# Optimization experiments

Hardware: AMD Instinct MI355X
Metric: run time of the kernel (lower is better)

The kernel has to match this reference:

```python
"""Bidirectional hybrid encoder trunk: DEPTH post-norm (DeepNorm) layers.

Each layer: one combined input projection whose columns are split into three
parallel head groups (short gated convolution, multi-scale centred pooling,
2-D Fourier mixing), each group RMS-normalised, concatenated and sent through
one output projection; then x <- LN(alpha*x + mix). Channel mixer: gated MLP
with a centred depthwise width-3 convolution on the gate branch before GELU;
x <- LN(alpha*x + ffn).

Input  x: (BATCH, SEQ, D_MODEL) float32
Output  : (BATCH, SEQ, D_MODEL)
"""
import jax, jax.numpy as jnp
from jax import lax

D_MODEL = 2048
BATCH = 8
SEQ = 4096
DEPTH = 2

HEAD_DIM = 128
D_MIX = D_MODEL
CONV_WIDTH = D_MIX // 2
POOL_WIDTH = D_MIX // 4
FOURIER_WIDTH = D_MIX // 4
POOL_WINDOWS = (2, 4, 8, 16)
POOL_GROUP = POOL_WIDTH // len(POOL_WINDOWS)
FOURIER_HEADS = FOURIER_WIDTH // HEAD_DIM
IN_COLS = 3 * CONV_WIDTH + POOL_WIDTH + FOURIER_WIDTH
D_FF = ((8 * D_MODEL // 3 + 255) // 256) * 256
ALPHA = (2.0 * DEPTH) ** 0.25
BETA = (8.0 * DEPTH) ** -0.25
LN_EPS = 1e-5
RMS_EPS = 1e-6


def layer_norm(x, g, b):
    xf = x.astype(jnp.float32)
    mu = jnp.mean(xf, axis=-1, keepdims=True)
    var = jnp.mean(jnp.square(xf - mu), axis=-1, keepdims=True)
    return ((xf - mu) * lax.rsqrt(var + LN_EPS)).astype(x.dtype) * g + b


def rms_norm(x, g):
    xf = x.astype(jnp.float32)
    ms = jnp.mean(jnp.square(xf), axis=-1, keepdims=True)
    return (xf * lax.rsqrt(ms + RMS_EPS)).astype(x.dtype) * g


def dwconv3_centred(h, w, b=None):
    hp = jnp.pad(h, ((0, 0), (1, 1), (0, 0)))
    y = hp[:, :-2] * w[0] + hp[:, 1:-1] * w[1] + hp[:, 2:] * w[2]
    return y if b is None else y + b


def multiscale_pool(h):
    bsz, s, c = h.shape
    hf = h.astype(jnp.float32)
    cs = jnp.concatenate([jnp.zeros((bsz, 1, c), jnp.float32), lax.cumsum(hf, axis=1)], axis=1)
    pos = jnp.arange(s)
    outs = []
    for gi, w in enumerate(POOL_WINDOWS):
        half = w // 2
        cg = cs[:, :, gi * POOL_GROUP:(gi + 1) * POOL_GROUP]
        hi = jnp.pad(cg[:, half:], ((0, 0), (0, half), (0, 0)), mode="edge")[:, :s]
        lo = jnp.pad(cg[:, :s - half], ((0, 0), (half, 0), (0, 0)))
        count = (jnp.minimum(pos + half, s) - jnp.maximum(pos - half, 0)).astype(jnp.float32)[None, :, None]
        outs.append((hi - lo) / count)
    pooled = jnp.concatenate(outs, axis=-1)
    return (pooled - hf).astype(h.dtype)


def fourier_mix(h):
    bsz, s, _ = h.shape
    hf = h.astype(jnp.float32).reshape(bsz, s, FOURIER_HEADS, HEAD_DIM)
    f = jnp.fft.fftn(hf, axes=(1, 3), norm="ortho").real
    return f.astype(h.dtype)


def setup_inputs(seed: int = 0) -> dict:
    key = jax.random.key(seed)
    ks = jax.random.split(key, 24)
    f32 = jnp.float32
    nrm = lambda k, shape, scale: jax.random.normal(k, shape, f32) * scale
    gain = lambda k, shape: 1.0 + 0.05 * jax.random.normal(k, shape, f32)
    bias = lambda k, shape: 0.02 * jax.random.normal(k, shape, f32)
    return {
        "x": jax.random.normal(ks[0], (BATCH, SEQ, D_MODEL), f32),
        "ln_in_g": gain(ks[1], (D_MODEL,)),
        "ln_in_b": bias(ks[2], (D_MODEL,)),
        "w_in": nrm(ks[3], (DEPTH, D_MODEL, IN_COLS), D_MODEL ** -0.5),
        "conv_a": nrm(ks[4], (DEPTH, 3, CONV_WIDTH), 3.0 ** -0.5),
        "pool_w": nrm(ks[5], (DEPTH, len(POOL_WINDOWS), POOL_GROUP, POOL_GROUP), POOL_GROUP ** -0.5),
        "pool_scale": gain(ks[6], (DEPTH, POOL_WIDTH)),
        "fourier_w": nrm(ks[7], (DEPTH, FOURIER_HEADS, HEAD_DIM, HEAD_DIM), HEAD_DIM ** -0.5),
        "mix_norm_g": gain(ks[8], (DEPTH, D_MIX)),
        "w_out": nrm(ks[9], (DEPTH, D_MIX, D_MODEL), BETA * D_MIX ** -0.5),
        "ln1_g": gain(ks[10], (DEPTH, D_MODEL)),
        "ln1_b": bias(ks[11], (DEPTH, D_MODEL)),
        "w_gate": nrm(ks[12], (DEPTH, D_MODEL, D_FF), D_MODEL ** -0.5),
        "w_up": nrm(ks[13], (DEPTH, D_MODEL, D_FF), D_MODEL ** -0.5),
        "ffn_conv_w": nrm(ks[14], (DEPTH, 3, D_FF), 3.0 ** -0.5),
        "ffn_conv_b": bias(ks[15], (DEPTH, D_FF)),
        "w_down": nrm(ks[16], (DEPTH, D_FF, D_MODEL), BETA * D_FF ** -0.5),
        "ln2_g": gain(ks[17], (DEPTH, D_MODEL)),
        "ln2_b": bias(ks[18], (DEPTH, D_MODEL)),
    }


def reference(x, ln_in_g, ln_in_b, w_in, conv_a, pool_w, pool_scale, fourier_w, mix_norm_g,
              w_out, ln1_g, ln1_b, w_gate, w_up, ffn_conv_w, ffn_conv_b, w_down, ln2_g, ln2_b):
    bsz, s, _ = x.shape
    x = layer_norm(x, ln_in_g, ln_in_b)
    c0, c1, c2 = CONV_WIDTH, 2 * CONV_WIDTH, 3 * CONV_WIDTH
    c3 = c2 + POOL_WIDTH
    for l in range(DEPTH):
        z = jnp.einsum("bsd,dc->bsc", x, w_in[l])
        gate_b, gate_c, v = z[..., :c0], z[..., c0:c1], z[..., c1:c2]
        y_a = gate_b * dwconv3_centred(gate_c * v, conv_a[l])
        pdiff = multiscale_pool(z[..., c2:c3]).reshape(bsz, s, len(POOL_WINDOWS), POOL_GROUP)
        y_b = jnp.einsum("bsgc,gcd->bsgd", pdiff, pool_w[l]).reshape(bsz, s, POOL_WIDTH) * pool_scale[l]
        fr = fourier_mix(z[..., c3:])
        y_c = jnp.einsum("bshc,hcd->bshd", fr, fourier_w[l]).reshape(bsz, s, FOURIER_WIDTH)
        g = mix_norm_g[l]
        mixed = jnp.concatenate([
            rms_norm(y_a, g[:c0]),
            rms_norm(y_b, g[c0:c0 + POOL_WIDTH]),
            rms_norm(y_c, g[c0 + POOL_WIDTH:]),
        ], axis=-1)
        mix_out = jnp.einsum("bsc,cd->bsd", mixed, w_out[l])
        x = layer_norm(ALPHA * x + mix_out, ln1_g[l], ln1_b[l])
        hg = dwconv3_centred(jnp.einsum("bsd,df->bsf", x, w_gate[l]), ffn_conv_w[l], ffn_conv_b[l])
        hu = jnp.einsum("bsd,df->bsf", x, w_up[l])
        ffn_out = jnp.einsum("bsf,fd->bsd", jax.nn.gelu(hg, approximate=False) * hu, w_down[l])
        x = layer_norm(ALPHA * x + ffn_out, ln2_g[l], ln2_b[l])
    return x
```

## Files before the change

### kernel.hip

```cpp
#include <hip/hip_runtime.h>
#include <hip/hip_cooperative_groups.h>
#include <cstdio>
#include <cstdint>
namespace cg = cooperative_groups;

#define LAS __attribute__((address_space(3)))
typedef unsigned short bf16_t;
typedef short bf16x8 __attribute__((ext_vector_type(8)));
typedef short s16x4 __attribute__((ext_vector_type(4)));
typedef float f32x4 __attribute__((ext_vector_type(4)));
typedef float f32x2 __attribute__((ext_vector_type(2)));
typedef unsigned u32x4 __attribute__((ext_vector_type(4)));
typedef unsigned u32x2 __attribute__((ext_vector_type(2)));

constexpr int D = 2048, BATCH = 8, SEQ = 4096, DEPTH = 2, M = BATCH * SEQ;
constexpr int NZ = 4608;
constexpr int ZC_GB = 0, ZC_GC = 1024, ZC_V = 2048, ZC_POOL = 3072, ZC_FR = 3584, ZC_FI = 4096;
constexpr int DFF = 5632, NGU = 2 * DFF;
constexpr float ALPHA = 1.4142135623730951f;
constexpr float LN_EPS = 1e-5f, RMS_EPS = 1e-6f;

constexpr size_t MiB = 1u << 20;
constexpr size_t WS_WIN = 0;
constexpr size_t WS_WO = 36 * MiB;
constexpr size_t WS_WGU = 52 * MiB;
constexpr size_t WS_WD = 140 * MiB;
constexpr size_t WS_PW = 184 * MiB;
constexpr size_t WS_XB = 185 * MiB;
constexpr size_t WS_BIG = 313 * MiB;
constexpr size_t WS_Z = WS_BIG;
constexpr size_t WS_MIX = WS_BIG + 288 * MiB;
constexpr size_t WS_YP = WS_BIG + 416 * MiB;
constexpr size_t WS_END = WS_BIG + 704 * MiB;

#ifndef PHMASK
#define PHMASK 0xFFFF
#endif
#define PH(n) ((PHMASK >> (n)) & 1)
constexpr int LDS_BYTES = 155648;

__device__ __forceinline__ unsigned cvt_pk_bf16(float lo, float hi) { unsigned r; asm volatile("v_cvt_pk_bf16_f32 %0, %1, %2" : "=v"(r) : "v"(lo), "v"(hi)); return r; }
__device__ __forceinline__ bf16_t f2bf(float x) { return (bf16_t)(cvt_pk_bf16(x, 0.f) & 0xffffu); }
__device__ __forceinline__ float bf_lo(unsigned w) { return __uint_as_float(w << 16); }
__device__ __forceinline__ float bf_hi(unsigned w) { return __uint_as_float(w & 0xffff0000u); }
__device__ __forceinline__ float bf2f(bf16_t b) { return __uint_as_float(((unsigned)b) << 16); }
__device__ __forceinline__ void unpack8(const u32x4 w, float (&f)[8]) {
    f[0] = bf_lo(w.x); f[1] = bf_hi(w.x); f[2] = bf_lo(w.y); f[3] = bf_hi(w.y); f[4] = bf_lo(w.z); f[5] = bf_hi(w.z); f[6] = bf_lo(w.w); f[7] = bf_hi(w.w);
}
__device__ __forceinline__ int launder(int x) { asm volatile("" : "+v"(x)); return x; }
__device__ __forceinline__ float wave_sum(float v) {
#pragma unroll
    for (int o = 1; o < 64; o <<= 1) v += __shfl_xor(v, o);
    return v;
}

namespace pg8 {
constexpr int BM = 256, BK = 64, HALF = 128, HTB = HALF * BK * 2, STAGE_BYTES = 8 * HTB, NXCD = 8, WGM = 8;
__host__ __device__ __forceinline__ int lds_byte(int r, int c) { const int st = (r >> 4) * 2 + (c >> 5), rr = r & 15, cc = c & 31, ob = rr * 64 + cc * 2; return st * 1024 + (ob ^ (((ob >> 9) & 1) << 5)); }
__host__ __device__ __forceinline__ void stage_rc(int b, int& R, int& C) { const int st = b / 1024, sb = b % 1024, swz = sb ^ (((sb >> 9) & 1) << 5); R = (st >> 1) * 16 + swz / 64; C = (st & 1) * 32 + (swz % 64) / 2; }
__host__ __device__ __forceinline__ int perm32(int rho) { const int n = rho >> 4, i = rho & 15; return 8 * (i >> 2) + 4 * n + (i & 3); }

struct Unit { int pm, pn; };
struct Gemm { const bf16_t* A; const bf16_t* Bt; int M, N, K, lda; };

struct StaticOrder {
    int nM, nN, nwg, G, c;
    __device__ void init(int M_, int N_, int G_, int c_) { nM = M_ / BM; nN = N_ / BM; nwg = nM * nN; G = G_; c = c_; }
    __device__ bool next(int i, Unit& u) const {
        const long L = (long)i * G + c; if (L >= nwg) return false;
        int wgid = (int)L; { const int q = nwg / NXCD, r = nwg % NXCD, xcd = wgid % NXCD, off = wgid / NXCD; wgid = (xcd < r ? xcd * (q + 1) : r * (q + 1) + (xcd - r) * q) + off; }
        const int nig = WGM * nN, gid = wgid / nig, fm = gid * WGM, gsz = (nM - fm) < WGM ? (nM - fm) : WGM;
        u.pm = fm + ((wgid % nig) % gsz); u.pn = (wgid % nig) / gsz; return true;
    }
};

struct EpiBf16 {
    static constexpr bool PERM = true;
    bf16_t* O; int ldc;
    __device__ __forceinline__ void operator()(const f32x4 (&acc)[2][2][4][2], const Unit& u, int wr, int wc, int fr, int fq) const {
        const int row0 = u.pm * BM + wr * 64 + fr; const int col0 = u.pn * BM + wc * 32 + 8 * fq;
#pragma unroll
        for (int ai = 0; ai < 2; ++ai)
#pragma unroll
            for (int m = 0; m < 4; ++m) { bf16_t* rowp = O + (size_t)(row0 + ai * HALF + m * 16) * ldc + col0;
#pragma unroll
                for (int bj = 0; bj < 2; ++bj) { const f32x4 v0 = acc[ai][bj][m][0], v1 = acc[ai][bj][m][1];
                    u32x4 w; w.x = cvt_pk_bf16(v0[0], v0[1]); w.y = cvt_pk_bf16(v0[2], v0[3]); w.z = cvt_pk_bf16(v1[0], v1[1]); w.w = cvt_pk_bf16(v1[2], v1[3]);
                    *(u32x4*)(rowp + bj * HALF) = w; } }
    }
};
struct EpiRes {
    static constexpr bool PERM = false;
    float* X; int ldc; float alpha;
    __device__ __forceinline__ void operator()(const f32x4 (&acc)[2][2][4][2], const Unit& u, int wr, int wc, int fr, int fq) const {
        const int row0 = u.pm * BM + wr * 64 + fr, col0 = u.pn * BM + wc * 32 + 4 * fq;
#pragma unroll
        for (int ai = 0; ai < 2; ++ai)
#pragma unroll
            for (int m = 0; m < 4; ++m) { float* rowp = X + (size_t)(row0 + ai * HALF + m * 16) * ldc + col0;
#pragma unroll
                for (int bj = 0; bj < 2; ++bj)
#pragma unroll
                    for (int n = 0; n < 2; ++n) { f32x4* p = (f32x4*)(rowp + bj * HALF + n * 16); const f32x4 xv = *p; *p = xv * alpha + acc[ai][bj][m][n]; }
                asm volatile("" ::: "memory"); }
    }
};

template <class Epi, bool ALIGN_EPI>
__device__ __forceinline__ void gemm_phase(LAS unsigned char* lds, const Gemm g, const StaticOrder& S, const Epi& E) {
    const int tid = launder(threadIdx.x), wid = __builtin_amdgcn_readfirstlane(tid >> 6), lane = tid & 63, wr = wid >> 2, wc = wid & 3, fr = lane & 15, fq = lane >> 4;
    const int K = g.K, nt = K / BK, lda = g.lda;
    unsigned voffA[2], voffB[2];
#pragma unroll
    for (int i = 0; i < 2; ++i) { int R, C; stage_rc(tid * 16 + i * 8192, R, C); const int Rb = Epi::PERM ? ((R & ~31) + perm32(R & 31)) : R;
        voffA[i] = (unsigned)(R * lda + C) * 2u; voffB[i] = (unsigned)(Rb * K + C) * 2u; }
    const size_t kstep = (size_t)(BK * 2);
    const size_t hstepA = (size_t)HALF * lda * 2, hstepB = (size_t)HALF * K * 2;
    const size_t tstepA = 2 * hstepA, tstepB = 2 * hstepB;
    const unsigned ldsw = (unsigned)wid * 1024u;
    const int aoff = lds_byte(wr * 64 + fr, fq * 8), boff = lds_byte(wc * 32 + fr, fq * 8);
#define PG8_SA(b, h) (((b) * 2 + (h)) * HTB)
#define PG8_SB(b, h) ((4 + (b) * 2 + (h)) * HTB)
#define PG8_STAGE(bufoff, gbase, voff) do { _Pragma("unroll") for (int _i = 0; _i < 2; ++_i) \
        __builtin_amdgcn_global_load_lds((const unsigned*)((const char*)(gbase) + (voff)[_i]), (LAS unsigned*)(lds + (bufoff) + ldsw + _i * 8192), 16, 0, 0); } while (0)
#define PG8_LDA(dst, b, h) do { _Pragma("unroll") for (int m = 0; m < 4; ++m) _Pragma("unroll") for (int k = 0; k < 2; ++k) dst[m][k] = *(const LAS bf16x8*)(lds + PG8_SA(b, h) + aoff + m * 2048 + k * 1024); } while (0)
#define PG8_LDB(dst, b, h) do { _Pragma("unroll") for (int n = 0; n < 2; ++n) _Pragma("unroll") for (int k = 0; k < 2; ++k) dst[n][k] = *(const LAS bf16x8*)(lds + PG8_SB(b, h) + boff + n * 2048 + k * 1024); } while (0)
#define PG8_MMA(ai, bj, At, Bt) do { __builtin_amdgcn_s_setprio(1); _Pragma("unroll") for (int m = 0; m < 4; ++m) _Pragma("unroll") for (int n = 0; n < 2; ++n) _Pragma("unroll") for (int k = 0; k < 2; ++k) \
        acc[ai][bj][m][n] = __builtin_amdgcn_mfma_f32_16x16x32_bf16(Bt[n][k], At[m][k], acc[ai][bj][m][n], 0, 0, 0); __builtin_amdgcn_s_setprio(0); } while (0)
#define PG8_WAIT_V(n) asm volatile("s_waitcnt vmcnt(" #n ")" ::: "memory")
#define PG8_WAIT_L(n) asm volatile("s_waitcnt lgkmcnt(" #n ")" ::: "memory")
#define PG8_BAR __builtin_amdgcn_s_barrier()
#define PG8_SCHED __builtin_amdgcn_sched_barrier(0)
    Unit cur, nxt; int ui = 0;
    if (!S.next(0, cur)) return;
    f32x4 acc[2][2][4][2];
#pragma unroll
    for (int a = 0; a < 2; ++a)
#pragma unroll
        for (int b = 0; b < 2; ++b)
#pragma unroll
            for (int m = 0; m < 4; ++m)
#pragma unroll
                for (int n = 0; n < 2; ++n) acc[a][b][m][n] = (f32x4){0.f, 0.f, 0.f, 0.f};
    bf16x8 At[4][2], B0[2][2], B1[2][2];
    const char* cA = (const char*)g.A + (size_t)cur.pm * tstepA; const char* cB = (const char*)g.Bt + (size_t)cur.pn * tstepB;
    PG8_STAGE(PG8_SB(0, 0), cB, voffB); PG8_STAGE(PG8_SB(0, 1), cB + hstepB, voffB); PG8_STAGE(PG8_SA(0, 0), cA, voffA); PG8_STAGE(PG8_SA(0, 1), cA + hstepA, voffA);
    if (wr == 1) PG8_BAR;
    PG8_WAIT_V(2); PG8_BAR;
    PG8_STAGE(PG8_SB(1, 0), cB + kstep, voffB); PG8_STAGE(PG8_SA(1, 0), cA + kstep, voffA); PG8_STAGE(PG8_SB(1, 1), cB + hstepB + kstep, voffB);
    PG8_WAIT_V(6); PG8_BAR;
    for (;;) {
        const bool has_next = S.next(ui + 1, nxt);
        const char* nA = has_next ? (const char*)g.A + (size_t)nxt.pm * tstepA : cA; const char* nB = has_next ? (const char*)g.Bt + (size_t)nxt.pn * tstepB : cB;
        for (int t = 0; t < nt; t += 2) {
            const bool last = (t == nt - 2);
            const char* a1 = cA + (size_t)(t + 1) * kstep;
            const char* a2 = last ? nA : cA + (size_t)(t + 2) * kstep; const char* b2 = last ? nB : cB + (size_t)(t + 2) * kstep;
            const char* a3 = a2 + kstep; const char* b3 = b2 + kstep;
            PG8_LDB(B0, 0, 0); PG8_LDB(B1, 0, 1); PG8_SCHED; PG8_LDA(At, 0, 0); PG8_STAGE(PG8_SA(1, 1), a1 + hstepA, voffA);
            PG8_WAIT_V(8); PG8_WAIT_L(0); PG8_BAR; PG8_MMA(0, 0, At, B0); PG8_MMA(0, 1, At, B1); PG8_BAR; PG8_SCHED;
            PG8_LDA(At, 0, 1); PG8_STAGE(PG8_SB(0, 0), b2, voffB); PG8_STAGE(PG8_SB(0, 1), b2 + hstepB, voffB); PG8_STAGE(PG8_SA(0, 0), a2, voffA);
            PG8_WAIT_V(8); PG8_WAIT_L(0); PG8_BAR; PG8_MMA(1, 0, At, B0); PG8_MMA(1, 1, At, B1); PG8_BAR; PG8_SCHED;
            PG8_LDB(B0, 1, 0); PG8_LDB(B1, 1, 1); PG8_SCHED; PG8_LDA(At, 1, 0); PG8_STAGE(PG8_SA(0, 1), a2 + hstepA, voffA);
            PG8_WAIT_V(8); PG8_WAIT_L(0); PG8_BAR; PG8_MMA(0, 0, At, B0); PG8_MMA(0, 1, At, B1); PG8_BAR; PG8_SCHED;
            PG8_LDA(At, 1, 1); PG8_STAGE(PG8_SB(1, 0), b3, voffB); PG8_STAGE(PG8_SB(1, 1), b3 + hstepB, voffB); PG8_STAGE(PG8_SA(1, 0), a3, voffA);
            PG8_WAIT_V(8); PG8_WAIT_L(0); PG8_BAR; PG8_MMA(1, 0, At, B0); PG8_MMA(1, 1, At, B1); PG8_BAR; PG8_SCHED;
        }
        if constexpr (ALIGN_EPI) { if (wr == 0) PG8_BAR; }
        E(acc, cur, wr, wc, fr, fq);
        if (!has_next) break;
#pragma unroll
        for (int a = 0; a < 2; ++a)
#pragma unroll
            for (int b = 0; b < 2; ++b)
#pragma unroll
                for (int m = 0; m < 4; ++m)
#pragma unroll
                    for (int n = 0; n < 2; ++n) acc[a][b][m][n] = (f32x4){0.f, 0.f, 0.f, 0.f};
        cur = nxt; cA = nA; cB = nB; ++ui;
        if constexpr (ALIGN_EPI) { if (wr == 1) PG8_BAR; }
    }
    PG8_WAIT_V(0);
    if constexpr (!ALIGN_EPI) { if (wr == 0) PG8_BAR; }
    PG8_BAR;
#undef PG8_SA
#undef PG8_SB
#undef PG8_STAGE
#undef PG8_LDA
#undef PG8_LDB
#undef PG8_MMA
#undef PG8_WAIT_V
#undef PG8_WAIT_L
#undef PG8_BAR
#undef PG8_SCHED
}
}

struct Args { const float* in[19]; float* out; unsigned char* ws; };

#define LDS_WAIT() asm volatile("s_waitcnt lgkmcnt(0)" ::: "memory")

__device__ __forceinline__ void p0_transpose_item(const float* W, int K, int pitch, int nblk, bf16_t* WT, int row_off, LAS float* scr, int item, int lane) {
    const int kb = item / nblk, nb = item % nblk, k0 = 64 * kb, n0 = 32 * nb;
#pragma unroll 8
    for (int i = 0; i < 32; ++i) { const int kk = 2 * i + (lane >> 5); scr[kk * 33 + (lane & 31)] = W[(size_t)(k0 + kk) * pitch + n0 + (lane & 31)]; }
    LDS_WAIT(); asm volatile("" ::: "memory");
    const int c = lane & 7;
#pragma unroll
    for (int j = 0; j < 4; ++j) { const int n = (lane >> 3) + 8 * j; const LAS float* s = scr + (8 * c) * 33 + n;
        u32x4 o; o.x = cvt_pk_bf16(s[0 * 33], s[1 * 33]); o.y = cvt_pk_bf16(s[2 * 33], s[3 * 33]); o.z = cvt_pk_bf16(s[4 * 33], s[5 * 33]); o.w = cvt_pk_bf16(s[6 * 33], s[7 * 33]);
        *(u32x4*)(WT + (size_t)(row_off + n0 + n) * K + k0 + 8 * c) = o; }
    LDS_WAIT(); asm volatile("" ::: "memory");
}

template <bool ADD>
__device__ __forceinline__ void ln_row(const float* xrow, const bf16_t* yrow, const float* g, const float* b, float* orow, bf16_t* obrow, int lane) {
    const f32x4* xr = (const f32x4*)xrow + lane;
    f32x4 v[8]; float s = 0.f;
    if (ADD) {
        const u32x2* yr = (const u32x2*)yrow + lane; u32x2 yv[8];
#pragma unroll
        for (int j = 0; j < 8; ++j) { v[j] = xr[64 * j]; yv[j] = yr[64 * j]; }
#pragma unroll
        for (int j = 0; j < 8; ++j) { v[j] = v[j] * ALPHA + (f32x4){bf_lo(yv[j].x), bf_hi(yv[j].x), bf_lo(yv[j].y), bf_hi(yv[j].y)}; s += (v[j].x + v[j].y) + (v[j].z + v[j].w); }
    } else {
#pragma unroll
    for (int j = 0; j < 8; ++j) { v[j] = xr[64 * j]; s += (v[j].x + v[j].y) + (v[j].z + v[j].w); }
    }
    const float mean = wave_sum(s) * (1.f / D); float s2 = 0.f;
#pragma unroll
    for (int j = 0; j < 8; ++j) { v[j] = v[j] - mean; s2 += (v[j].x * v[j].x + v[j].y * v[j].y) + (v[j].z * v[j].z + v[j].w * v[j].w); }
    const float rstd = 1.f / sqrtf(wave_sum(s2) * (1.f / D) + LN_EPS);
    const f32x4* gp = (const f32x4*)g + lane; const f32x4* bp = (const f32x4*)b + lane;
    f32x4* op = (f32x4*)orow + lane; u32x2* ob = (u32x2*)obrow + lane;
#pragma unroll
    for (int j = 0; j < 8; ++j) { const f32x4 o = v[j] * rstd * gp[64 * j] + bp[64 * j]; op[64 * j] = o;
        u32x2 w; w.x = cvt_pk_bf16(o.x, o.y); w.y = cvt_pk_bf16(o.z, o.w); ob[64 * j] = w; }
}

__global__ void __launch_bounds__(512, 2) fwd_kernel(Args args) {
    extern __shared__ __attribute__((aligned(16))) unsigned char lds_raw[];
    LAS unsigned char* lds = (LAS unsigned char*)lds_raw;
    cg::grid_group grid = cg::this_grid();
    const int tid0 = threadIdx.x, wave = __builtin_amdgcn_readfirstlane(tid0 >> 6);
    const int G = gridDim.x, bid = blockIdx.x;
    const int gw = bid * 8 + wave, NGW = G * 8;
    unsigned char* ws = args.ws;
    float* X = args.out;
    bf16_t* XB = (bf16_t*)(ws + WS_XB);
    bf16_t* Z = (bf16_t*)(ws + WS_Z);
    bf16_t* MIX = (bf16_t*)(ws + WS_MIX);
    bf16_t* YP = (bf16_t*)(ws + WS_YP);
    bf16_t* GU = (bf16_t*)(ws + WS_BIG);
    bf16_t* PWT = (bf16_t*)(ws + WS_PW);
    bf16_t* Y1 = (bf16_t*)(ws + WS_Z);

    if (PH(0)) {
        const int tid = launder(tid0), lane = tid & 63;
        for (int it = bid; it < 256; it += G) {
            const int l = it >> 7, h = (it >> 5) & 3, cs = (it >> 4) & 1, kc = it & 15;
            LAS float* CW = (LAS float*)lds;
            {
                const int c = tid >> 2, d0 = (tid & 3) * 32;
                float a[32];
#pragma unroll
                for (int j = 0; j < 32; ++j) a[j] = 0.f;
                const float* Wf = args.in[7] + ((size_t)(l * 4 + h) * 128) * 128 + d0;
                for (int cp = 0; cp < 128; ++cp) {
                    const float fr_ = (float)((c * cp) & 127) * (1.f / 128.f);
                    const float tw = cs ? -__builtin_amdgcn_sinf(fr_) : __builtin_amdgcn_cosf(fr_);
                    const f32x4* wr_ = (const f32x4*)(Wf + (size_t)cp * 128);
#pragma unroll
                    for (int j = 0; j < 8; ++j) { const f32x4 w = wr_[j]; a[4 * j] += tw * w.x; a[4 * j + 1] += tw * w.y; a[4 * j + 2] += tw * w.z; a[4 * j + 3] += tw * w.w; }
                }
#pragma unroll
                for (int j = 0; j < 32; ++j) CW[c * 128 + d0 + j] = a[j] * 0.08838834764831845f;
            }
            __syncthreads();
            {
                const int k = kc * 128 + (tid & 127), d0 = (tid >> 7) * 32;
                float a[32];
#pragma unroll
                for (int j = 0; j < 32; ++j) a[j] = 0.f;
                const float* wrow = args.in[3] + ((size_t)l * D + k) * 4096 + 3584 + h * 128;
                for (int c4 = 0; c4 < 32; ++c4) {
                    const f32x4 wv = *(const f32x4*)(wrow + 4 * c4);
#pragma unroll
                    for (int cc = 0; cc < 4; ++cc) { const float av = wv[cc]; const LAS f32x4* cwp = (const LAS f32x4*)(CW + (4 * c4 + cc) * 128 + d0);
#pragma unroll
                        for (int j = 0; j < 8; ++j) { const f32x4 w = cwp[j]; a[4 * j] += av * w.x; a[4 * j + 1] += av * w.y; a[4 * j + 2] += av * w.z; a[4 * j + 3] += av * w.w; } }
                }
                bf16_t* dst = (bf16_t*)(ws + WS_WIN) + ((size_t)l * NZ + ZC_FR + cs * 512 + h * 128 + d0) * D + k;
#pragma unroll
                for (int j = 0; j < 32; ++j) dst[(size_t)j * D] = f2bf(a[j]);
            }
            __syncthreads();
        }
        {
            LAS float* scr = (LAS float*)(lds + wave * 16384);
            constexpr int I_IN = 32 * 112, I_O = 32 * 64, I_G = 32 * 176, I_D = 88 * 64, I_L = I_IN + I_O + 2 * I_G + I_D;
            for (int it = gw; it < 2 * I_L; it += NGW) {
                const int l = it / I_L; int r = it - l * I_L;
                if (r < I_IN) { p0_transpose_item(args.in[3] + (size_t)l * D * 4096, D, 4096, 112, (bf16_t*)(ws + WS_WIN) + (size_t)l * NZ * D, 0, scr, r, lane); continue; } r -= I_IN;
                if (r < I_O) { p0_transpose_item(args.in[9] + (size_t)l * D * D, D, D, 64, (bf16_t*)(ws + WS_WO) + (size_t)l * D * D, 0, scr, r, lane); continue; } r -= I_O;
                if (r < I_G) { p0_transpose_item(args.in[12] + (size_t)l * D * DFF, D, DFF, 176, (bf16_t*)(ws + WS_WGU) + (size_t)l * NGU * D, 0, scr, r, lane); continue; } r -= I_G;
                if (r < I_G) { p0_transpose_item(args.in[13] + (size_t)l * D * DFF, D, DFF, 176, (bf16_t*)(ws + WS_WGU) + (size_t)l * NGU * D, DFF, scr, r, lane); continue; } r -= I_G;
                p0_transpose_item(args.in[16] + (size_t)l * DFF * D, DFF, D, 64, (bf16_t*)(ws + WS_WD) + (size_t)l * D * DFF, 0, scr, r, lane);
            }
        }
        for (int i = bid * 512 + tid; i < 2 * 4 * 128 * 128; i += G * 512) { const int c = i & 127, d = (i >> 7) & 127, lg = i >> 14; PWT[i] = f2bf(args.in[5][((size_t)lg * 128 + c) * 128 + d]); }
        for (int m = gw; m < M; m += NGW) ln_row<false>(args.in[0] + (size_t)m * D, nullptr, args.in[1], args.in[2], X + (size_t)m * D, XB + (size_t)m * D, lane);
    }
    grid.sync();

    for (int l = 0; l < DEPTH; ++l) {
        if (PH(1)) {
            pg8::Gemm g{XB, (const bf16_t*)(ws + WS_WIN) + (size_t)l * NZ * D, M, NZ, D, D}; pg8::StaticOrder S; S.init(M, NZ, G, bid);
            pg8::EpiBf16 E{Z, NZ};
            pg8::gemm_phase<pg8::EpiBf16, true>(lds, g, S, E);
        }
        grid.sync();
        if (PH(2)) {
            const int tid = launder(tid0), lane = tid & 63;
            const float* gmix = args.in[8] + (size_t)l * D;
            LAS unsigned char* M1p = lds;
            LAS unsigned char* tile = lds + 128 * 272;
            for (int i = tid; i < 128 * 128; i += 512) {
                const int o = i >> 7, ks_ = (i >> 5) & 3, kq = (i >> 3) & 3, e = (i >> 2) & 1, q = i & 3;
                const int ro = o >> 6, k1 = o & 63, ri = ks_ >> 1, t1 = (ks_ & 1) * 32 + 16 * e + 4 * kq + q;
                const float fr_ = (float)((k1 * t1) & 63) * (1.f / 64.f);
                const float c = __builtin_amdgcn_cosf(fr_) * 0.125f, s = __builtin_amdgcn_sinf(fr_) * 0.125f;
                const float v = (ro == ri) ? c : (ro == 0 ? s : -s);
                *(LAS bf16_t*)(M1p + o * 272 + (i & 127) * 2) = f2bf(v);
            }
            __syncthreads();
            const int fr = lane & 15, fq = lane >> 4, qq = fr >> 2, pp = fr & 3;
            for (int it = bid; it < 1024; it += G) {
                const int b = it >> 7, t2 = (it >> 1) & 63, half = it & 1;
#pragma unroll
                for (int i = 0; i < 8; ++i) { const int idx = tid + 512 * i, row = idx >> 6, ch = idx & 63, ri = ch >> 5, cc = ch & 31;
                    const u32x4 v = *(const u32x4*)(Z + (size_t)(b * SEQ + 64 * row + t2) * NZ + ZC_FR + ri * 512 + half * 256 + cc * 8);
                    *(LAS u32x4*)(tile + row * 1056 + ri * 512 + cc * 16) = v; }
                __syncthreads();
                f32x4 acc[8][2];
#pragma unroll
                for (int a = 0; a < 8; ++a) { acc[a][0] = (f32x4){0.f, 0.f, 0.f, 0.f}; acc[a][1] = (f32x4){0.f, 0.f, 0.f, 0.f}; }
#pragma unroll
                for (int ks_ = 0; ks_ < 4; ++ks_) {
                    const int ri = ks_ >> 1, T0 = (ks_ & 1) * 32;
                    bf16x8 bfrag[2];
#pragma unroll
                    for (int nb = 0; nb < 2; ++nb) {
                        const int cb = (ri * 256 + 32 * wave + nb * 16 + 4 * pp) * 2;
                        const s16x4 lo = __builtin_amdgcn_ds_read_tr16_b64_v4i16((LAS s16x4*)(tile + (T0 + 4 * fq + qq) * 1056 + cb));
                        const s16x4 hi = __builtin_amdgcn_ds_read_tr16_b64_v4i16((LAS s16x4*)(tile + (T0 + 16 + 4 * fq + qq) * 1056 + cb));
                        bfrag[nb] = (bf16x8){lo.x, lo.y, lo.z, lo.w, hi.x, hi.y, hi.z, hi.w};
                    }
#pragma unroll
                    for (int ob = 0; ob < 8; ++ob) {
                        const bf16x8 af = *(const LAS bf16x8*)(M1p + (ob * 16 + fr) * 272 + (ks_ * 32 + fq * 8) * 2);
                        acc[ob][0] = __builtin_amdgcn_mfma_f32_16x16x32_bf16(af, bfrag[0], acc[ob][0], 0, 0, 0);
                        acc[ob][1] = __builtin_amdgcn_mfma_f32_16x16x32_bf16(af, bfrag[1], acc[ob][1], 0, 0, 0);
                    }
                }
#pragma unroll
                for (int ob = 0; ob < 4; ++ob)
#pragma unroll
                    for (int e = 0; e < 4; ++e) {
                        const int k1 = ob * 16 + 4 * fq + e;
                        const float fr_ = (float)(k1 * t2) * (1.f / 4096.f);
                        const float ct = __builtin_amdgcn_cosf(fr_), st = __builtin_amdgcn_sinf(fr_);
                        bf16_t* dst = YP + ((size_t)((b * 64 + k1) * 64 + t2)) * 1024 + half * 256 + 32 * wave + fr;
#pragma unroll
                        for (int nb = 0; nb < 2; ++nb) {
                            const float yr = acc[ob][nb][e], yi = acc[ob + 4][nb][e];
                            dst[nb * 16] = f2bf(yr * ct + yi * st);
                            dst[512 + nb * 16] = f2bf(yi * ct - yr * st);
                        }
                    }
                __syncthreads();
            }
            {
                LAS unsigned char* Ht = lds;
                LAS unsigned char* Pt = lds + 48 * 1040;
                LAS float* red = (LAS float*)(lds + 48 * 1040 + 32 * 1040);
                const bf16_t* pw = PWT + (size_t)l * 4 * 128 * 128;
                const float* pscale = args.in[6] + (size_t)l * 512;
                const int g_ = wave >> 1, dh = wave & 1;
                for (int it = bid; it < M / 32; it += G) {
                    const int r0 = it * 32, t0 = r0 & (SEQ - 1);
#pragma unroll
                    for (int i = 0; i < 6; ++i) { const int idx = tid + 512 * i, row = idx >> 6, ch = idx & 63; const int t = t0 - 8 + row;
                        u32x4 v = (u32x4){0u, 0u, 0u, 0u};
                        if (t >= 0 && t < SEQ) v = *(const u32x4*)(Z + (size_t)(r0 - 8 + row) * NZ + ZC_POOL + ch * 8);
                        *(LAS u32x4*)(Ht + row * 1040 + ch * 16) = v; }
                    __syncthreads();
                    {
                        const int c = tid, gi = c >> 7, hf = 1 << gi;
                        float s = 0.f;
                        for (int j = -hf; j < hf; ++j) s += bf2f(*(const LAS bf16_t*)(Ht + (8 + j) * 1040 + c * 2));
                        for (int tt = 0; tt < 32; ++tt) {
                            const int t = t0 + tt;
                            const int hi_ = (t + hf < SEQ) ? t + hf : SEQ, lo_ = (t - hf > 0) ? t - hf : 0;
                            const float cnt = (float)(hi_ - lo_);
                            const float hc = bf2f(*(const LAS bf16_t*)(Ht + (8 + tt) * 1040 + c * 2));
                            *(LAS bf16_t*)(Pt + tt * 1040 + c * 2) = f2bf(s / cnt - hc);
                            s += bf2f(*(const LAS bf16_t*)(Ht + (8 + tt + hf) * 1040 + c * 2)) - bf2f(*(const LAS bf16_t*)(Ht + (8 + tt - hf) * 1040 + c * 2));
                        }
                    }
                    __syncthreads();
                    f32x4 acc[2][4];
#pragma unroll
                    for (int a = 0; a < 2; ++a)
#pragma unroll
                        for (int n = 0; n < 4; ++n) acc[a][n] = (f32x4){0.f, 0.f, 0.f, 0.f};
#pragma unroll
                    for (int ks_ = 0; ks_ < 4; ++ks_) {
                        bf16x8 tf[2];
#pragma unroll
                        for (int mb = 0; mb < 2; ++mb) tf[mb] = *(const LAS bf16x8*)(Pt + (mb * 16 + fr) * 1040 + (g_ * 128 + ks_ * 32 + fq * 8) * 2);
#pragma unroll
                        for (int nb = 0; nb < 4; ++nb) {
                            const bf16x8 wf = *(const bf16x8*)(pw + ((size_t)(g_ * 128 + dh * 64 + nb * 16 + fr)) * 128 + ks_ * 32 + fq * 8);
                            acc[0][nb] = __builtin_amdgcn_mfma_f32_16x16x32_bf16(wf, tf[0], acc[0][nb], 0, 0, 0);
                            acc[1][nb] = __builtin_amdgcn_mfma_f32_16x16x32_bf16(wf, tf[1], acc[1][nb], 0, 0, 0);
                        }
                    }
                    float ssq[2] = {0.f, 0.f};
#pragma unroll
                    for (int nb = 0; nb < 4; ++nb) { const f32x4 sc = *(const f32x4*)(pscale + g_ * 128 + dh * 64 + nb * 16 + 4 * fq);
#pragma unroll
                        for (int mb = 0; mb < 2; ++mb) { acc[mb][nb] = acc[mb][nb] * sc; const f32x4 v = acc[mb][nb]; ssq[mb] += (v.x * v.x + v.y * v.y) + (v.z * v.z + v.w * v.w); } }
#pragma unroll
                    for (int mb = 0; mb < 2; ++mb) { ssq[mb] += __shfl_xor(ssq[mb], 16); ssq[mb] += __shfl_xor(ssq[mb], 32); if (fq == 0) red[(mb * 16 + fr) * 8 + wave] = ssq[mb]; }
                    __syncthreads();
#pragma unroll
                    for (int mb = 0; mb < 2; ++mb) {
                        const LAS f32x4* rp = (const LAS f32x4*)(red + (mb * 16 + fr) * 8); const f32x4 ra = rp[0], rb = rp[1];
                        const float tot = ((ra.x + ra.y) + (ra.z + ra.w)) + ((rb.x + rb.y) + (rb.z + rb.w));
                        const float rstd = 1.f / sqrtf(tot * (1.f / 512.f) + RMS_EPS);
                        bf16_t* orow = MIX + (size_t)(r0 + mb * 16 + fr) * D + 1024 + g_ * 128 + dh * 64 + 4 * fq;
#pragma unroll
                        for (int nb = 0; nb < 4; ++nb) { const f32x4 gm = *(const f32x4*)(gmix + 1024 + g_ * 128 + dh * 64 + nb * 16 + 4 * fq); const f32x4 o = acc[mb][nb] * rstd * gm;
                            u32x2 w; w.x = cvt_pk_bf16(o.x, o.y); w.y = cvt_pk_bf16(o.z, o.w); *(u32x2*)(orow + nb * 16) = w; }
                    }
                    __syncthreads();
                }
            }
            {
                const float* ca = args.in[4] + (size_t)l * 3 * 1024;
                float a0[16], a1[16], a2[16], gm[16];
#pragma unroll
                for (int h = 0; h < 2; ++h)
#pragma unroll
                    for (int j = 0; j < 8; ++j) { const int c = h * 512 + lane * 8 + j; a0[h * 8 + j] = ca[c]; a1[h * 8 + j] = ca[1024 + c]; a2[h * 8 + j] = ca[2048 + c]; gm[h * 8 + j] = gmix[c]; }
                for (int run = gw; run < M / 16; run += NGW) {
                    const int r0 = run * 16, t0 = r0 & (SEQ - 1);
                    float up[16], uc[16], un[16];
#define LOAD_U(dst, r) do { _Pragma("unroll") for (int h = 0; h < 2; ++h) { const bf16_t* zp = Z + (size_t)(r) * NZ + h * 512 + lane * 8; \
                        float c_[8], v_[8]; unpack8(*(const u32x4*)(zp + ZC_GC), c_); unpack8(*(const u32x4*)(zp + ZC_V), v_); \
                        _Pragma("unroll") for (int j = 0; j < 8; ++j) dst[h * 8 + j] = c_[j] * v_[j]; } } while (0)
                    if (t0 > 0) { LOAD_U(up, r0 - 1); } else {
#pragma unroll
                        for (int j = 0; j < 16; ++j) up[j] = 0.f; }
                    LOAD_U(uc, r0);
                    for (int i = 0; i < 16; ++i) {
                        const int r = r0 + i;
                        if (t0 + i < SEQ - 1) { LOAD_U(un, r + 1); } else {
#pragma unroll
                            for (int j = 0; j < 16; ++j) un[j] = 0.f; }
                        float y[16]; float ss = 0.f;
#pragma unroll
                        for (int h = 0; h < 2; ++h) { float gb[8]; unpack8(*(const u32x4*)(Z + (size_t)r * NZ + ZC_GB + h * 512 + lane * 8), gb);
#pragma unroll
                            for (int j = 0; j < 8; ++j) { const int k = h * 8 + j; y[k] = gb[j] * (a0[k] * up[k] + a1[k] * uc[k] + a2[k] * un[k]); ss += y[k] * y[k]; } }
                        const float rstd = 1.f / sqrtf(wave_sum(ss) * (1.f / 1024.f) + RMS_EPS);
#pragma unroll
                        for (int h = 0; h < 2; ++h) { u32x4 w;
                            w.x = cvt_pk_bf16(y[h * 8 + 0] * rstd * gm[h * 8 + 0], y[h * 8 + 1] * rstd * gm[h * 8 + 1]); w.y = cvt_pk_bf16(y[h * 8 + 2] * rstd * gm[h * 8 + 2], y[h * 8 + 3] * rstd * gm[h * 8 + 3]);
                            w.z = cvt_pk_bf16(y[h * 8 + 4] * rstd * gm[h * 8 + 4], y[h * 8 + 5] * rstd * gm[h * 8 + 5]); w.w = cvt_pk_bf16(y[h * 8 + 6] * rstd * gm[h * 8 + 6], y[h * 8 + 7] * rstd * gm[h * 8 + 7]);
                            *(u32x4*)(MIX + (size_t)r * D + h * 512 + lane * 8) = w; }
#pragma unroll
                        for (int j = 0; j < 16; ++j) { up[j] = uc[j]; uc[j] = un[j]; }
                    }
#undef LOAD_U
                }
            }
        }
        grid.sync();
        if (PH(3)) {
            const int tid = launder(tid0), lane = tid & 63;
            const float* gmix = args.in[8] + (size_t)l * D;
            LAS unsigned char* M2p = lds;
            LAS unsigned char* tile = lds + 64 * 272;
            LAS float* red = (LAS float*)(lds + 64 * 272 + 64 * 2080);
            for (int i = tid; i < 64 * 128; i += 512) {
                const int o = i >> 7, ks_ = (i >> 5) & 3, kq = (i >> 3) & 3, e = (i >> 2) & 1, q = i & 3;
                const int ri = ks_ >> 1, t2 = (ks_ & 1) * 32 + 16 * e + 4 * kq + q;
                const float fr_ = (float)((o * t2) & 63) * (1.f / 64.f);
                const float v = (ri == 0 ? __builtin_amdgcn_cosf(fr_) : __builtin_amdgcn_sinf(fr_)) * 0.125f;
                *(LAS bf16_t*)(M2p + o * 272 + (i & 127) * 2) = f2bf(v);
            }
            __syncthreads();
            const int fr = lane & 15, fq = lane >> 4, qq = fr >> 2, pp = fr & 3;
            for (int it = bid; it < 512; it += G) {
                const int b = it >> 6, k1 = it & 63;
                const bf16_t* src = YP + (size_t)((b * 64 + k1) * 64) * 1024;
#pragma unroll
                for (int i = 0; i < 16; ++i) { const int idx = tid + 512 * i, row = idx >> 7, ch = idx & 127;
                    *(LAS u32x4*)(tile + row * 2080 + ch * 16) = *(const u32x4*)(src + (size_t)row * 1024 + ch * 8); }
                __syncthreads();
                f32x4 acc[4][4];
#pragma unroll
                for (int a = 0; a < 4; ++a)
#pragma unroll
                    for (int n = 0; n < 4; ++n) acc[a][n] = (f32x4){0.f, 0.f, 0.f, 0.f};
#pragma unroll
                for (int ks_ = 0; ks_ < 4; ++ks_) {
                    const int ri = ks_ >> 1, T0 = (ks_ & 1) * 32;
                    bf16x8 af[4];
#pragma unroll
                    for (int ob = 0; ob < 4; ++ob) af[ob] = *(const LAS bf16x8*)(M2p + (ob * 16 + fr) * 272 + (ks_ * 32 + fq * 8) * 2);
#pragma unroll
                    for (int nb = 0; nb < 4; ++nb) {
                        const int cb = (ri * 512 + 64 * wave + nb * 16 + 4 * pp) * 2;
                        const s16x4 lo = __builtin_amdgcn_ds_read_tr16_b64_v4i16((LAS s16x4*)(tile + (T0 + 4 * fq + qq) * 2080 + cb));
                        const s16x4 hi = __builtin_amdgcn_ds_read_tr16_b64_v4i16((LAS s16x4*)(tile + (T0 + 16 + 4 * fq + qq) * 2080 + cb));
                        const bf16x8 bf = (bf16x8){lo.x, lo.y, lo.z, lo.w, hi.x, hi.y, hi.z, hi.w};
#pragma unroll
                        for (int ob = 0; ob < 4; ++ob) acc[ob][nb] = __builtin_amdgcn_mfma_f32_16x16x32_bf16(af[ob], bf, acc[ob][nb], 0, 0, 0);
                    }
                }
#pragma unroll
                for (int ob = 0; ob < 4; ++ob)
#pragma unroll
                    for (int e = 0; e < 4; ++e) {
                        float s = 0.f;
#pragma unroll
                        for (int nb = 0; nb < 4; ++nb) s += acc[ob][nb][e] * acc[ob][nb][e];
                        s += __shfl_xor(s, 1); s += __shfl_xor(s, 2); s += __shfl_xor(s, 4); s += __shfl_xor(s, 8);
                        if (fr == 0) red[(ob * 16 + 4 * fq + e) * 8 + wave] = s;
                    }
                __syncthreads();
                float gmv[4];
#pragma unroll
                for (int nb = 0; nb < 4; ++nb) gmv[nb] = gmix[1536 + 64 * wave + nb * 16 + fr];
#pragma unroll
                for (int ob = 0; ob < 4; ++ob)
#pragma unroll
                    for (int e = 0; e < 4; ++e) {
                        const int k2 = ob * 16 + 4 * fq + e;
                        const LAS f32x4* rp = (const LAS f32x4*)(red + k2 * 8); const f32x4 ra = rp[0], rb = rp[1];
                        const float tot = ((ra.x + ra.y) + (ra.z + ra.w)) + ((rb.x + rb.y) + (rb.z + rb.w));
                        const float rstd = 1.f / sqrtf(tot * (1.f / 512.f) + RMS_EPS);
                        bf16_t* orow = MIX + (size_t)(b * SEQ + k1 + 64 * k2) * D + 1536 + 64 * wave + fr;
#pragma unroll
                        for (int nb = 0; nb < 4; ++nb) orow[nb * 16] = f2bf(acc[ob][nb][e] * rstd * gmv[nb]);
                    }
                __syncthreads();
            }
        }
        grid.sync();
        if (PH(4)) {
            pg8::Gemm g{MIX, (const bf16_t*)(ws + WS_WO) + (size_t)l * D * D, M, D, D, D}; pg8::StaticOrder S; S.init(M, D, G, bid);
            pg8::EpiBf16 E{Y1, D};
            pg8::gemm_phase<pg8::EpiBf16, true>(lds, g, S, E);
        }
        grid.sync();
        if (PH(5)) { const int lane = launder(tid0) & 63; for (int m = gw; m < M; m += NGW) ln_row<true>(X + (size_t)m * D, Y1 + (size_t)m * D, args.in[10] + (size_t)l * D, args.in[11] + (size_t)l * D, X + (size_t)m * D, XB + (size_t)m * D, lane); }
        grid.sync();
        if (PH(6)) {
            pg8::Gemm g{XB, (const bf16_t*)(ws + WS_WGU) + (size_t)l * NGU * D, M, NGU, D, D}; pg8::StaticOrder S; S.init(M, NGU, G, bid);
            pg8::EpiBf16 E{GU, NGU};
            pg8::gemm_phase<pg8::EpiBf16, true>(lds, g, S, E);
        }
        grid.sync();
        if (PH(7)) {
            const int tid = launder(tid0);
            const float* cw = args.in[14] + (size_t)l * 3 * DFF; const float* cb = args.in[15] + (size_t)l * DFF;
            constexpr int NCH = DFF / 8, NRUN = M / 16;
            for (int idx = bid * 512 + tid; idx < NCH * NRUN; idx += G * 512) {
                const int ch = idx % NCH, run = idx / NCH, r0 = run * 16, t0 = r0 & (SEQ - 1), c0 = ch * 8;
                float w0[8], w1[8], w2[8], bb[8];
#pragma unroll
                for (int j = 0; j < 8; ++j) { w0[j] = cw[c0 + j]; w1[j] = cw[DFF + c0 + j]; w2[j] = cw[2 * DFF + c0 + j]; bb[j] = cb[c0 + j]; }
                float gp[8], gc[8], gn[8];
                if (t0 > 0) unpack8(*(const u32x4*)(GU + (size_t)(r0 - 1) * NGU + c0), gp); else {
#pragma unroll
                    for (int j = 0; j < 8; ++j) gp[j] = 0.f; }
                unpack8(*(const u32x4*)(GU + (size_t)r0 * NGU + c0), gc);
                for (int i = 0; i < 16; ++i) {
                    const int r = r0 + i;
                    if (t0 + i < SEQ - 1) unpack8(*(const u32x4*)(GU + (size_t)(r + 1) * NGU + c0), gn); else {
#pragma unroll
                        for (int j = 0; j < 8; ++j) gn[j] = 0.f; }
                    float uu[8]; unpack8(*(const u32x4*)(GU + (size_t)r * NGU + DFF + c0), uu);
                    float o[8];
#pragma unroll
                    for (int j = 0; j < 8; ++j) { const float y = w0[j] * gp[j] + w1[j] * gc[j] + w2[j] * gn[j] + bb[j]; o[j] = 0.5f * y * (1.f + erff(y * 0.70710678118654752f)) * uu[j]; }
                    u32x4 w; w.x = cvt_pk_bf16(o[0], o[1]); w.y = cvt_pk_bf16(o[2], o[3]); w.z = cvt_pk_bf16(o[4], o[5]); w.w = cvt_pk_bf16(o[6], o[7]);
                    *(u32x4*)(GU + (size_t)r * NGU + DFF + c0) = w;
#pragma unroll
                    for (int j = 0; j < 8; ++j) { gp[j] = gc[j]; gc[j] = gn[j]; }
                }
            }
        }
        grid.sync();
        if (PH(8)) {
            pg8::Gemm g{GU + DFF, (const bf16_t*)(ws + WS_WD) + (size_t)l * D * DFF, M, D, DFF, NGU}; pg8::StaticOrder S; S.init(M, D, G, bid);
            pg8::EpiBf16 E{XB, D};
            pg8::gemm_phase<pg8::EpiBf16, true>(lds, g, S, E);
        }
        grid.sync();
        if (PH(9)) { const int lane = launder(tid0) & 63; for (int m = gw; m < M; m += NGW) ln_row<true>(X + (size_t)m * D, XB + (size_t)m * D, args.in[17] + (size_t)l * D, args.in[18] + (size_t)l * D, X + (size_t)m * D, XB + (size_t)m * D, lane); }
        grid.sync();
    }
}

extern "C" void kernel_launch(void* const* d_in, const int* in_sizes, int n_in, void* d_out, int out_size, void* d_ws, size_t ws_size, hipStream_t stream) {
    static int grid_blocks = 0;
    if (grid_blocks == 0) {
        if (n_in != 19 || out_size != M * D || ws_size < WS_END) { fprintf(stderr, "kernel_launch: unexpected shapes (n_in %d, out %d, ws %zu, need %zu)\n", n_in, out_size, ws_size, (size_t)WS_END); grid_blocks = -1; return; }
        int dev = 0, cus = 0, per_cu = 0;
        (void)hipGetDevice(&dev);
        (void)hipDeviceGetAttribute(&cus, hipDeviceAttributeMultiprocessorCount, dev);
        if (hipFuncSetAttribute((const void*)fwd_kernel, hipFuncAttributeMaxDynamicSharedMemorySize, LDS_BYTES) != hipSuccess) { fprintf(stderr, "kernel_launch: hipFuncSetAttribute failed\n"); grid_blocks = -1; return; }
        if (hipOccupancyMaxActiveBlocksPerMultiprocessor(&per_cu, (const void*)fwd_kernel, 512, LDS_BYTES) != hipSuccess || per_cu < 1) { fprintf(stderr, "kernel_launch: occupancy query failed (%d)\n", per_cu); (void)hipGetLastError(); per_cu = 1; }
        grid_blocks = cus * per_cu;
        if (grid_blocks > 256) grid_blocks = 256;
    }
    if (grid_blocks < 0) return;
    Args a{};
    for (int i = 0; i < 19; ++i) a.in[i] = (const float*)d_in[i];
    a.out = (float*)d_out; a.ws = (unsigned char*)d_ws;
    void* kargs[] = {&a};
    hipError_t e = hipLaunchCooperativeKernel((const void*)fwd_kernel, dim3(grid_blocks), dim3(512), kargs, LDS_BYTES, stream);
    if (e != hipSuccess) fprintf(stderr, "cooperative launch failed: %s (grid %d)\n", hipGetErrorString(e), grid_blocks);
}
```

Baseline: 7.798 ms.

## Fuse FFN gate conv, GELU and up-multiply into gate/up GEMM epilogue

Interleaves the gate and up weight rows so that each GEMM output tile holds matching gate and up columns. The epilogue then applies the centred width-3 conv using DPP lane rotations and LDS halos, a polynomial erf-based GELU, and the multiply by the up branch, writing only the DFF-wide H buffer. Tile-boundary rows are stashed as fp32 edge buffers and fixed up in a small follow-up phase. This removes the separate pass that read and rewrote the full gate/up activation buffer, at the cost of a heavier epilogue, an approximate GELU, and an extra barrier inside the epilogue.

```diff
diff --git a/kernel.hip b/kernel.hip
--- a/kernel.hip
+++ b/kernel.hip
@@ -31,7 +31,9 @@
 constexpr size_t WS_Z = WS_BIG;
 constexpr size_t WS_MIX = WS_BIG + 288 * MiB;
 constexpr size_t WS_YP = WS_BIG + 416 * MiB;
-constexpr size_t WS_END = WS_BIG + 704 * MiB;
+constexpr size_t WS_EDGE = WS_BIG + 480 * MiB;
+constexpr size_t EDGE_ELEMS = (size_t)128 * 2 * 5632;
+constexpr size_t WS_END = WS_EDGE + 18 * MiB;
 
 #ifndef PHMASK
 #define PHMASK 0xFFFF
@@ -103,6 +105,60 @@
 #pragma unroll
                     for (int n = 0; n < 2; ++n) { f32x4* p = (f32x4*)(rowp + bj * HALF + n * 16); const f32x4 xv = *p; *p = xv * alpha + acc[ai][bj][m][n]; }
                 asm volatile("" ::: "memory"); }
+    }
+};
+
+__device__ __forceinline__ f32x2 gelu_pk(f32x2 v) {
+    const f32x2 av = __builtin_elementwise_abs(v), d = av * 0.2316418882f + 1.0f;
+    f32x2 t; t.x = __builtin_amdgcn_rcpf(d.x); t.y = __builtin_amdgcn_rcpf(d.y);
+    f32x2 q = t * 0.5307027145f + (-0.7265760135f); q = q * t + 0.7107068705f; q = q * t + (-0.142248368f); q = q * t + 0.127414796f; q = q * t;
+    const f32x2 s = (v * v) * (-0.72134752044f);
+    f32x2 e; e.x = __builtin_amdgcn_exp2f(s.x); e.y = __builtin_amdgcn_exp2f(s.y);
+    const f32x2 m = v * (q * e), r = v - m;
+    f32x2 o; o.x = v.x < 0.f ? m.x : r.x; o.y = v.y < 0.f ? m.y : r.y; return o;
+}
+__device__ __forceinline__ f32x4 gelu4(f32x4 v) { const f32x2 a = gelu_pk((f32x2){v.x, v.y}), b = gelu_pk((f32x2){v.z, v.w}); return (f32x4){a.x, a.y, b.x, b.y}; }
+__device__ __forceinline__ float dpp_ror1(float x) { return __builtin_bit_cast(float, __builtin_amdgcn_update_dpp(0, __builtin_bit_cast(int, x), 0x121, 0xf, 0xf, false)); }
+__device__ __forceinline__ float dpp_rol1(float x) { return __builtin_bit_cast(float, __builtin_amdgcn_update_dpp(0, __builtin_bit_cast(int, x), 0x12F, 0xf, 0xf, false)); }
+__device__ __forceinline__ f32x4 ror4(f32x4 v) { return (f32x4){dpp_ror1(v.x), dpp_ror1(v.y), dpp_ror1(v.z), dpp_ror1(v.w)}; }
+__device__ __forceinline__ f32x4 rol4(f32x4 v) { return (f32x4){dpp_rol1(v.x), dpp_rol1(v.y), dpp_rol1(v.z), dpp_rol1(v.w)}; }
+__device__ __forceinline__ f32x4 sel4(bool c, f32x4 a, f32x4 b) { return (f32x4){c ? a.x : b.x, c ? a.y : b.y, c ? a.z : b.z, c ? a.w : b.w}; }
+
+struct EpiGU {
+    static constexpr bool PERM = true;
+    bf16_t* H; int ldh; const float* cw; const float* cb; int dff; float* EG; float* EP; float* EU; LAS float* halo;
+    __device__ __forceinline__ void operator()(const f32x4 (&acc)[2][2][4][2], const Unit& u, int wr, int wc, int fr, int fq) const {
+        const int fl = wc * 32 + 8 * fq, f0 = u.pn * HALF + fl;
+#pragma unroll
+        for (int ai = 0; ai < 2; ++ai) { LAS float* hp = halo + ((ai * 2 + wr) * 2) * 128 + fl;
+            if (fr == 0) { *(LAS f32x4*)(hp) = acc[ai][0][0][0]; *(LAS f32x4*)(hp + 4) = acc[ai][0][0][1]; }
+            if (fr == 15) { *(LAS f32x4*)(hp + 128) = acc[ai][0][3][0]; *(LAS f32x4*)(hp + 132) = acc[ai][0][3][1]; } }
+        asm volatile("s_waitcnt lgkmcnt(0)" ::: "memory"); __builtin_amdgcn_s_barrier(); asm volatile("" ::: "memory");
+        const f32x4 zero4 = (f32x4){0.f, 0.f, 0.f, 0.f};
+#pragma unroll
+        for (int n = 0; n < 2; ++n) {
+            const f32x4 w0 = *(const f32x4*)(cw + f0 + 4 * n), w1 = *(const f32x4*)(cw + dff + f0 + 4 * n), w2 = *(const f32x4*)(cw + 2 * dff + f0 + 4 * n), bb = *(const f32x4*)(cb + f0 + 4 * n);
+#pragma unroll
+            for (int ai = 0; ai < 2; ++ai) {
+                const int idx = ai * 2 + wr;
+                const f32x4 hprev = (idx > 0) ? *(const LAS f32x4*)(halo + ((idx - 1) * 2 + 1) * 128 + fl + 4 * n) : zero4;
+                const f32x4 hnext = (idx < 3) ? *(const LAS f32x4*)(halo + ((idx + 1) * 2) * 128 + fl + 4 * n) : zero4;
+                f32x4 rr[4], rl[4];
+#pragma unroll
+                for (int m = 0; m < 4; ++m) { rr[m] = ror4(acc[ai][0][m][n]); rl[m] = rol4(acc[ai][0][m][n]); }
+#pragma unroll
+                for (int m = 0; m < 4; ++m) {
+                    const f32x4 pv = sel4(fr == 0, m > 0 ? rr[m > 0 ? m - 1 : 0] : hprev, rr[m]);
+                    const f32x4 nx = sel4(fr == 15, m < 3 ? rl[m < 3 ? m + 1 : 3] : hnext, rl[m]);
+                    const f32x4 y = w0 * pv + w1 * acc[ai][0][m][n] + w2 * nx + bb;
+                    if (ai == 0 && m == 0) { if (wr == 0 && fr == 0) { const size_t eo = ((size_t)u.pm * 2 + 0) * dff + f0 + 4 * n; *(f32x4*)(EG + eo) = acc[0][0][0][n]; *(f32x4*)(EP + eo) = y; *(f32x4*)(EU + eo) = acc[0][1][0][n]; } }
+                    if (ai == 1 && m == 3) { if (wr == 1 && fr == 15) { const size_t eo = ((size_t)u.pm * 2 + 1) * dff + f0 + 4 * n; *(f32x4*)(EG + eo) = acc[1][0][3][n]; *(f32x4*)(EP + eo) = y; *(f32x4*)(EU + eo) = acc[1][1][3][n]; } }
+                    const f32x4 o = gelu4(y) * acc[ai][1][m][n];
+                    u32x2 w; w.x = cvt_pk_bf16(o.x, o.y); w.y = cvt_pk_bf16(o.z, o.w);
+                    *(u32x2*)(H + (size_t)(u.pm * BM + ai * HALF + wr * 64 + m * 16 + fr) * ldh + f0 + 4 * n) = w;
+                }
+            }
+        }
     }
 };
 
@@ -200,8 +256,9 @@
 
 #define LDS_WAIT() asm volatile("s_waitcnt lgkmcnt(0)" ::: "memory")
 
-__device__ __forceinline__ void p0_transpose_item(const float* W, int K, int pitch, int nblk, bf16_t* WT, int row_off, LAS float* scr, int item, int lane) {
+__device__ __forceinline__ void p0_transpose_item(const float* W, int K, int pitch, int nblk, bf16_t* WT, int row_off, LAS float* scr, int item, int lane, int il = 0) {
     const int kb = item / nblk, nb = item % nblk, k0 = 64 * kb, n0 = 32 * nb;
+    const int rbase = il ? ((n0 >> 7) * 256 + (n0 & 127) + (il == 2 ? 128 : 0)) : row_off + n0;
 #pragma unroll 8
     for (int i = 0; i < 32; ++i) { const int kk = 2 * i + (lane >> 5); scr[kk * 33 + (lane & 31)] = W[(size_t)(k0 + kk) * pitch + n0 + (lane & 31)]; }
     LDS_WAIT(); asm volatile("" ::: "memory");
@@ -209,7 +266,7 @@
 #pragma unroll
     for (int j = 0; j < 4; ++j) { const int n = (lane >> 3) + 8 * j; const LAS float* s = scr + (8 * c) * 33 + n;
         u32x4 o; o.x = cvt_pk_bf16(s[0 * 33], s[1 * 33]); o.y = cvt_pk_bf16(s[2 * 33], s[3 * 33]); o.z = cvt_pk_bf16(s[4 * 33], s[5 * 33]); o.w = cvt_pk_bf16(s[6 * 33], s[7 * 33]);
-        *(u32x4*)(WT + (size_t)(row_off + n0 + n) * K + k0 + 8 * c) = o; }
+        *(u32x4*)(WT + (size_t)(rbase + n) * K + k0 + 8 * c) = o; }
     LDS_WAIT(); asm volatile("" ::: "memory");
 }
 
@@ -251,7 +308,8 @@
     bf16_t* Z = (bf16_t*)(ws + WS_Z);
     bf16_t* MIX = (bf16_t*)(ws + WS_MIX);
     bf16_t* YP = (bf16_t*)(ws + WS_YP);
-    bf16_t* GU = (bf16_t*)(ws + WS_BIG);
+    bf16_t* HB = (bf16_t*)(ws + WS_BIG);
+    float* EDG = (float*)(ws + WS_EDGE);
     bf16_t* PWT = (bf16_t*)(ws + WS_PW);
     bf16_t* Y1 = (bf16_t*)(ws + WS_Z);
 
@@ -303,8 +361,8 @@
                 const int l = it / I_L; int r = it - l * I_L;
                 if (r < I_IN) { p0_transpose_item(args.in[3] + (size_t)l * D * 4096, D, 4096, 112, (bf16_t*)(ws + WS_WIN) + (size_t)l * NZ * D, 0, scr, r, lane); continue; } r -= I_IN;
                 if (r < I_O) { p0_transpose_item(args.in[9] + (size_t)l * D * D, D, D, 64, (bf16_t*)(ws + WS_WO) + (size_t)l * D * D, 0, scr, r, lane); continue; } r -= I_O;
-                if (r < I_G) { p0_transpose_item(args.in[12] + (size_t)l * D * DFF, D, DFF, 176, (bf16_t*)(ws + WS_WGU) + (size_t)l * NGU * D, 0, scr, r, lane); continue; } r -= I_G;
-                if (r < I_G) { p0_transpose_item(args.in[13] + (size_t)l * D * DFF, D, DFF, 176, (bf16_t*)(ws + WS_WGU) + (size_t)l * NGU * D, DFF, scr, r, lane); continue; } r -= I_G;
+                if (r < I_G) { p0_transpose_item(args.in[12] + (size_t)l * D * DFF, D, DFF, 176, (bf16_t*)(ws + WS_WGU) + (size_t)l * NGU * D, 0, scr, r, lane, 1); continue; } r -= I_G;
+                if (r < I_G) { p0_transpose_item(args.in[13] + (size_t)l * D * DFF, D, DFF, 176, (bf16_t*)(ws + WS_WGU) + (size_t)l * NGU * D, DFF, scr, r, lane, 2); continue; } r -= I_G;
                 p0_transpose_item(args.in[16] + (size_t)l * DFF * D, DFF, D, 64, (bf16_t*)(ws + WS_WD) + (size_t)l * D * DFF, 0, scr, r, lane);
             }
         }
@@ -571,43 +629,28 @@
         grid.sync();
         if (PH(6)) {
             pg8::Gemm g{XB, (const bf16_t*)(ws + WS_WGU) + (size_t)l * NGU * D, M, NGU, D, D}; pg8::StaticOrder S; S.init(M, NGU, G, bid);
-            pg8::EpiBf16 E{GU, NGU};
-            pg8::gemm_phase<pg8::EpiBf16, true>(lds, g, S, E);
+            pg8::EpiGU E{HB, DFF, args.in[14] + (size_t)l * 3 * DFF, args.in[15] + (size_t)l * DFF, DFF, EDG, EDG + EDGE_ELEMS, EDG + 2 * EDGE_ELEMS, (LAS float*)(lds + pg8::STAGE_BYTES)};
+            pg8::gemm_phase<pg8::EpiGU, true>(lds, g, S, E);
         }
         grid.sync();
         if (PH(7)) {
             const int tid = launder(tid0);
-            const float* cw = args.in[14] + (size_t)l * 3 * DFF; const float* cb = args.in[15] + (size_t)l * DFF;
-            constexpr int NCH = DFF / 8, NRUN = M / 16;
-            for (int idx = bid * 512 + tid; idx < NCH * NRUN; idx += G * 512) {
-                const int ch = idx % NCH, run = idx / NCH, r0 = run * 16, t0 = r0 & (SEQ - 1), c0 = ch * 8;
-                float w0[8], w1[8], w2[8], bb[8];
-#pragma unroll
-                for (int j = 0; j < 8; ++j) { w0[j] = cw[c0 + j]; w1[j] = cw[DFF + c0 + j]; w2[j] = cw[2 * DFF + c0 + j]; bb[j] = cb[c0 + j]; }
-                float gp[8], gc[8], gn[8];
-                if (t0 > 0) unpack8(*(const u32x4*)(GU + (size_t)(r0 - 1) * NGU + c0), gp); else {
-#pragma unroll
-                    for (int j = 0; j < 8; ++j) gp[j] = 0.f; }
-                unpack8(*(const u32x4*)(GU + (size_t)r0 * NGU + c0), gc);
-                for (int i = 0; i < 16; ++i) {
-                    const int r = r0 + i;
-                    if (t0 + i < SEQ - 1) unpack8(*(const u32x4*)(GU + (size_t)(r + 1) * NGU + c0), gn); else {
-#pragma unroll
-                        for (int j = 0; j < 8; ++j) gn[j] = 0.f; }
-                    float uu[8]; unpack8(*(const u32x4*)(GU + (size_t)r * NGU + DFF + c0), uu);
-                    float o[8];
-#pragma unroll
-                    for (int j = 0; j < 8; ++j) { const float y = w0[j] * gp[j] + w1[j] * gc[j] + w2[j] * gn[j] + bb[j]; o[j] = 0.5f * y * (1.f + erff(y * 0.70710678118654752f)) * uu[j]; }
-                    u32x4 w; w.x = cvt_pk_bf16(o[0], o[1]); w.y = cvt_pk_bf16(o[2], o[3]); w.z = cvt_pk_bf16(o[4], o[5]); w.w = cvt_pk_bf16(o[6], o[7]);
-                    *(u32x4*)(GU + (size_t)r * NGU + DFF + c0) = w;
-#pragma unroll
-                    for (int j = 0; j < 8; ++j) { gp[j] = gc[j]; gc[j] = gn[j]; }
-                }
+            const float* cw = args.in[14] + (size_t)l * 3 * DFF;
+            constexpr int NCH = DFF / 4;
+            for (int idx = bid * 512 + tid; idx < 128 * 2 * NCH; idx += G * 512) {
+                const int ch = idx % NCH, pe = idx / NCH, e = pe & 1, pm = pe >> 1, f = ch * 4;
+                if (e == 0 ? ((pm & 15) == 0) : ((pm & 15) == 15)) continue;
+                const size_t eo = (size_t)pe * DFF + f, no = (size_t)(e == 0 ? (pm - 1) * 2 + 1 : (pm + 1) * 2) * DFF + f;
+                const f32x4 wv = *(const f32x4*)(cw + (e == 0 ? 0 : 2 * DFF) + f);
+                const f32x4 y = *(const f32x4*)(EDG + EDGE_ELEMS + eo) + wv * *(const f32x4*)(EDG + no);
+                const f32x4 o = pg8::gelu4(y) * *(const f32x4*)(EDG + 2 * EDGE_ELEMS + eo);
+                u32x2 w; w.x = cvt_pk_bf16(o.x, o.y); w.y = cvt_pk_bf16(o.z, o.w);
+                *(u32x2*)(HB + (size_t)(pm * 256 + (e == 0 ? 0 : 255)) * DFF + f) = w;
             }
         }
         grid.sync();
         if (PH(8)) {
-            pg8::Gemm g{GU + DFF, (const bf16_t*)(ws + WS_WD) + (size_t)l * D * DFF, M, D, DFF, NGU}; pg8::StaticOrder S; S.init(M, D, G, bid);
+            pg8::Gemm g{HB, (const bf16_t*)(ws + WS_WD) + (size_t)l * D * DFF, M, D, DFF, DFF}; pg8::StaticOrder S; S.init(M, D, G, bid);
             pg8::EpiBf16 E{XB, D};
             pg8::gemm_phase<pg8::EpiBf16, true>(lds, g, S, E);
         }
```

Result: faster. 7.290 ms (-6.5%).
